# Kernel optimization log

Measured on AMD Instinct MI355X. Metric: run time of the kernel, lower is better.

The kernel has to match this reference:

```python
import jax, jax.numpy as jnp
from jax import lax
import numpy as np

D_MODEL = 1024
BATCH = 8
SEQ = 2048
DEPTH = 2
DEC_BATCH = 128
DEC_SEQ = 4
PAST_LEN = 16384

N_META = 16
CHUNK = 64
N_MIXERS = 4
GROUP_WIDTH = D_MODEL // N_MIXERS
N_HEADS = 4
HEAD_DIM = GROUP_WIDTH // N_HEADS
GLA_DK = HEAD_DIM // 2
GLA_RANK = 16
GLA_GATE_NORM = 16.0
CONV_W = 4
D_FF = -((-8 * D_MODEL) // (3 * 256)) * 256
ALPHA = (2 * DEPTH) ** 0.25
BETA = (8 * DEPTH) ** -0.25
RET_THETA_BASE = 10000.0
LN_EPS = 1e-5
NORM_EPS = 1e-6
GATE_CLAMP = 1e-6
IN_SPLITS = (GROUP_WIDTH, GROUP_WIDTH, GROUP_WIDTH, N_HEADS, N_HEADS, GROUP_WIDTH,
             GROUP_WIDTH, GROUP_WIDTH, GROUP_WIDTH, GROUP_WIDTH,
             N_HEADS * GLA_DK, N_HEADS * GLA_DK, GROUP_WIDTH, GLA_RANK, GROUP_WIDTH,
             GROUP_WIDTH, GROUP_WIDTH, GROUP_WIDTH, GROUP_WIDTH)
VALUE_SPLITS = (2, 8, 12, 17)
D_IN = sum(IN_SPLITS)


def _layer_norm(x, g, b):
    xf = x.astype(jnp.float32)
    mu = jnp.mean(xf, -1, keepdims=True)
    var = jnp.mean(jnp.square(xf - mu), -1, keepdims=True)
    return ((xf - mu) * lax.rsqrt(var + LN_EPS) * g + b).astype(x.dtype)


def _head_rms(o, g):
    o = o * lax.rsqrt(jnp.mean(jnp.square(o), -1, keepdims=True) + NORM_EPS)
    return o.reshape(o.shape[:2] + (-1,)) * g


def _head_group_norm(o, g):
    mu = jnp.mean(o, -1, keepdims=True)
    var = jnp.mean(jnp.square(o - mu), -1, keepdims=True)
    o = (o - mu) * lax.rsqrt(var + LN_EPS)
    return o.reshape(o.shape[:2] + (-1,)) * g


def _l2norm(x):
    x = x.astype(jnp.float32)
    return x * lax.rsqrt(jnp.sum(jnp.square(x), -1, keepdims=True) + NORM_EPS)


def _masked_exp(diff, mask):
    return jnp.where(mask, jnp.exp(jnp.where(mask, diff, 0.0)), 0.0)


def _rope(x, pos):
    half = x.shape[-1] // 2
    inv = 1.0 / (RET_THETA_BASE ** jnp.linspace(0.0, 1.0, half, dtype=jnp.float32))
    ang = pos[:, None] * inv[None, :]
    cos = jnp.cos(ang)[None, :, None, :]
    sin = jnp.sin(ang)[None, :, None, :]
    x1, x2 = x[..., :half], x[..., half:]
    return jnp.concatenate([x1 * cos - x2 * sin, x1 * sin + x2 * cos], -1)


def _gla_chunk(s, inp):
    q, k, v, g = (a.astype(jnp.float32) for a in inp)
    c = q.shape[1]
    b = jnp.cumsum(g, axis=1)
    incl = jnp.tril(jnp.ones((c, c), bool))[None, :, :, None, None]
    diff = b[:, :, None] - b[:, None, :]
    dec = _masked_exp(diff, incl)
    att = jnp.einsum('bthk,bshk,btshk->bhts', q, k, dec)
    o = (jnp.einsum('bthk,bhkv->bthv', q * jnp.exp(b), s)
         + jnp.einsum('bhts,bshv->bthv', att, v))
    b_last = b[:, -1]
    s_new = (jnp.exp(b_last)[..., None] * s
             + jnp.einsum('bshk,bshv->bhkv', k * jnp.exp(b_last[:, None] - b), v))
    return s_new, o


def _delta_chunk(s, inp):
    q, k, v, beta, g = (a.astype(jnp.float32) for a in inp)
    c = q.shape[1]
    b = jnp.cumsum(g, axis=1)
    incl = jnp.tril(jnp.ones((c, c), bool))
    strict = jnp.tril(jnp.ones((c, c), bool), -1)
    diff = (b[:, :, None] - b[:, None, :]).transpose(0, 3, 1, 2)
    dec = _masked_exp(diff, incl[None, None])
    kk = jnp.einsum('bthk,bshk->bhts', k, k)
    qk = jnp.einsum('bthk,bshk->bhts', q, k)
    a_mat = jnp.where(strict, beta.transpose(0, 2, 1)[..., None] * dec * kk, 0.0)
    gam = jnp.exp(b)
    rhs = (beta[..., None] * (v - gam[..., None] * jnp.einsum('bthk,bhkv->bthv', k, s))).transpose(0, 2, 1, 3)
    u = lax.linalg.triangular_solve(a_mat + jnp.eye(c, dtype=jnp.float32), rhs,
                                    left_side=True, lower=True, unit_diagonal=True)
    o = (gam[..., None] * jnp.einsum('bthk,bhkv->bthv', q, s)
         + jnp.einsum('bhts,bhsv->bthv', dec * qk, u))
    b_last = b[:, -1]
    s_new = (jnp.exp(b_last)[..., None, None] * s
             + jnp.einsum('bshk,bhsv->bhkv', k * jnp.exp(b_last[:, None] - b)[..., None], u))
    return s_new, o


def _segmented(step, s0, xs, lead, chunk):
    s = s0.astype(jnp.float32)
    outs = []
    if lead > 0:
        s, o = step(s, tuple(a[:, :lead] for a in xs))
        outs.append(o)
        xs = tuple(a[:, lead:] for a in xs)
    bsz, t = xs[0].shape[:2]
    n = t // chunk
    blocks = tuple(jnp.moveaxis(a.reshape((bsz, n, chunk) + a.shape[2:]), 1, 0) for a in xs)
    s, o = lax.scan(step, s, blocks)
    outs.append(jnp.moveaxis(o, 0, 1).reshape((bsz, t) + o.shape[3:]))
    return s.astype(s0.dtype), jnp.concatenate(outs, axis=1)


def _mixers(h, conv_buf, s_delta, s_hgrn, s_gla, s_ret, pos, lead, chunk, lb,
            w_in, conv_w, a_log, dt_bias, delta_g, hgrn_g, gla_wg, gla_bg, gla_g, ret_g, w_out):
    bsz, t, _ = h.shape
    f32 = jnp.float32
    heads = lambda a: a.reshape(bsz, t, N_HEADS, -1)
    silu = jax.nn.silu
    proj = h @ w_in
    (a_q, a_k, a_v, a_beta, a_alpha, a_gate, b_q, b_f, b_i, b_gate,
     c_q, c_k, c_v, c_lr, c_gate, d_q, d_k, d_v, d_gate) = jnp.split(
        proj, np.cumsum(IN_SPLITS)[:-1].tolist(), axis=-1)

    conv_in = jnp.concatenate([conv_buf.astype(proj.dtype),
                               jnp.concatenate([a_q, a_k, a_v], -1)], axis=1)
    new_conv = conv_in[:, conv_in.shape[1] - (CONV_W - 1):]
    conv_out = silu(sum(conv_in[:, j:j + t] * conv_w[j] for j in range(CONV_W)))
    aq, ak, av = jnp.split(conv_out, 3, axis=-1)
    aq = _l2norm(heads(aq)) * HEAD_DIM ** -0.5
    ak = _l2norm(heads(ak))
    beta = jax.nn.sigmoid(a_beta.astype(f32))
    log_alpha = -jnp.exp(a_log.astype(f32)) * jax.nn.softplus(a_alpha.astype(f32) + dt_bias)
    s_a, o_a = _segmented(_delta_chunk, s_delta, (aq, ak, heads(av), beta, log_alpha), lead, chunk)
    o_a = _head_rms(o_a, delta_g) * silu(a_gate.astype(f32))

    z = heads(b_f).astype(f32)
    lbh = lb.reshape(N_HEADS, HEAD_DIM).astype(f32)
    b_k = (1.0 - lbh) * jax.nn.sigmoid(-z)
    log_f = jnp.log1p(-jnp.clip(b_k, 0.0, 1.0 - GATE_CLAMP))
    s_b, o_b = _segmented(_gla_chunk, s_hgrn, (silu(heads(b_q)), b_k, heads(b_i), log_f), lead, chunk)
    o_b = _head_rms(o_b, hgrn_g) * silu(b_gate.astype(f32))

    c_logg = jax.nn.log_sigmoid((c_lr @ gla_wg + gla_bg).astype(f32)) / GLA_GATE_NORM
    s_c, o_c = _segmented(_gla_chunk, s_gla,
                          (heads(c_q) * GLA_DK ** -0.5, heads(c_k), heads(c_v), heads(c_logg)),
                          lead, chunk)
    o_c = _head_rms(o_c, gla_g) * silu(c_gate.astype(f32))

    dq = _rope(heads(d_q).astype(f32), pos)
    dk = _rope(heads(d_k).astype(f32), pos) * HEAD_DIM ** -0.5
    log_gamma = jnp.log1p(-jnp.exp2(-5.0 - jnp.arange(N_HEADS, dtype=f32)))
    d_logg = jnp.broadcast_to(log_gamma[:, None], dq.shape)
    s_d, o_d = _segmented(_gla_chunk, s_ret, (dq, dk, heads(d_v), d_logg), lead, chunk)
    o_d = _head_group_norm(o_d, ret_g) * silu(d_gate.astype(f32))

    o = jnp.concatenate([o_a, o_b, o_c, o_d], -1).astype(h.dtype) @ w_out
    return o, new_conv, s_a, s_b, s_c, s_d


def _trunk(x, conv_bufs, s_delta, s_hgrn, s_gla, s_ret, pos, lead, chunk, lb,
           w_in, conv_w, delta_a_log, delta_dt_bias, delta_norm_g, hgrn_norm_g,
           gla_w_gate, gla_b_gate, gla_norm_g, ret_norm_g, w_out, ln1_g, ln1_b,
           w_ffn_gate, w_ffn_up, w_ffn_down, ln2_g, ln2_b):
    new = ([], [], [], [], [])
    for l in range(DEPTH):
        m, *st = _mixers(x, conv_bufs[l], s_delta[l], s_hgrn[l], s_gla[l], s_ret[l], pos, lead, chunk,
                         lb[l], w_in[l], conv_w[l], delta_a_log[l], delta_dt_bias[l], delta_norm_g[l],
                         hgrn_norm_g[l], gla_w_gate[l], gla_b_gate[l], gla_norm_g[l], ret_norm_g[l],
                         w_out[l])
        for lst, s in zip(new, st):
            lst.append(s)
        x = _layer_norm(ALPHA * x + m, ln1_g[l], ln1_b[l])
        f = (jax.nn.silu(x @ w_ffn_gate[l]) * (x @ w_ffn_up[l])) @ w_ffn_down[l]
        x = _layer_norm(ALPHA * x + f, ln2_g[l], ln2_b[l])
    return (x,) + tuple(jnp.stack(lst) for lst in new)


def setup_inputs(seed: int = 0) -> dict:
    key = jax.random.key(seed)
    ks = jax.random.split(key, 32)
    f32 = jnp.float32
    nrm = lambda k, shape, scale: jax.random.normal(k, shape, f32) * scale
    col_scale = jnp.concatenate([jnp.full((n,), BETA if i in VALUE_SPLITS else 1.0, f32)
                                 for i, n in enumerate(IN_SPLITS)])
    dt = jnp.exp(jax.random.uniform(ks[13], (DEPTH, N_HEADS), f32, np.log(1e-3), np.log(1e-1)))
    return {
        "x_prompt": nrm(ks[0], (BATCH, SEQ, D_MODEL), 1.0),
        "x_sample": nrm(ks[1], (DEC_BATCH, DEC_SEQ, D_MODEL), 1.0),
        "state_delta_conv": nrm(ks[2], (DEPTH, DEC_BATCH, CONV_W - 1, 3 * GROUP_WIDTH), 1.0),
        "state_delta": nrm(ks[3], (DEPTH, DEC_BATCH, N_HEADS, HEAD_DIM, HEAD_DIM), 0.1),
        "state_hgrn": nrm(ks[4], (DEPTH, DEC_BATCH, N_HEADS, HEAD_DIM, HEAD_DIM), 0.5),
        "state_gla": nrm(ks[5], (DEPTH, DEC_BATCH, N_HEADS, GLA_DK, HEAD_DIM), 0.5),
        "state_ret": nrm(ks[6], (DEPTH, DEC_BATCH, N_HEADS, HEAD_DIM, HEAD_DIM), 0.5),
        "meta_tokens": nrm(ks[7], (N_META, D_MODEL), 1.0),
        "emb_ln_g": 1.0 + nrm(ks[8], (D_MODEL,), 0.02),
        "emb_ln_b": nrm(ks[9], (D_MODEL,), 0.02),
        "w_in": nrm(ks[10], (DEPTH, D_MODEL, D_IN), D_MODEL ** -0.5) * col_scale,
        "conv_w": nrm(ks[11], (DEPTH, CONV_W, 3 * GROUP_WIDTH), CONV_W ** -0.5),
        "delta_a_log": jnp.log(jax.random.uniform(ks[12], (DEPTH, N_HEADS), f32, 1.0, 16.0)),
        "delta_dt_bias": dt + jnp.log(-jnp.expm1(-dt)),
        "delta_norm_g": 1.0 + nrm(ks[14], (DEPTH, GROUP_WIDTH), 0.02),
        "hgrn_lb_logits": nrm(ks[15], (DEPTH, GROUP_WIDTH), 1.0),
        "hgrn_norm_g": 1.0 + nrm(ks[16], (DEPTH, GROUP_WIDTH), 0.02),
        "gla_w_gate": nrm(ks[17], (DEPTH, GLA_RANK, N_HEADS * GLA_DK), GLA_RANK ** -0.5),
        "gla_b_gate": nrm(ks[18], (DEPTH, N_HEADS * GLA_DK), 0.1),
        "gla_norm_g": 1.0 + nrm(ks[19], (DEPTH, GROUP_WIDTH), 0.02),
        "ret_norm_g": 1.0 + nrm(ks[20], (DEPTH, GROUP_WIDTH), 0.02),
        "w_out": nrm(ks[21], (DEPTH, N_MIXERS * GROUP_WIDTH, D_MODEL), D_MODEL ** -0.5) * BETA,
        "ln1_g": 1.0 + nrm(ks[22], (DEPTH, D_MODEL), 0.02),
        "ln1_b": nrm(ks[23], (DEPTH, D_MODEL), 0.02),
        "w_ffn_gate": nrm(ks[24], (DEPTH, D_MODEL, D_FF), D_MODEL ** -0.5) * BETA,
# ... rest of the reference not shown
```

## Files before the change

### kernel.hip

```cpp
#include <hip/hip_runtime.h>
#include <hip/hip_cooperative_groups.h>
#include <cstdio>
#include <cstdint>
namespace cg = cooperative_groups;

#ifndef COOP
#define COOP 1
#endif

typedef unsigned short bf16_t;
typedef short bf16x8 __attribute__((ext_vector_type(8)));
typedef float f32x4 __attribute__((ext_vector_type(4)));

constexpr int DM = 1024, NB = 8, TPR = 2064, NSB = 128, TS = 4;
constexpr int MP = NB * TPR;
constexpr int MS = NSB * TS;
constexpr int MT = MP + MS;
constexpr int DIN = 3864, DINP = 3968, DFF = 2816;
constexpr float ALPHA = 1.41421356237309515f;

constexpr size_t SZ_WIN = (size_t)DINP * 1024 * 2, SZ_WOUT = (size_t)1024 * 1024 * 2, SZ_WGU = (size_t)5632 * 1024 * 2, SZ_WDN = (size_t)1024 * 2816 * 2;
constexpr size_t OFF_CS = 0;
constexpr size_t OFF_WIN = 532480;
constexpr size_t OFF_WOUT = OFF_WIN + 2 * SZ_WIN;
constexpr size_t OFF_WGU = OFF_WOUT + 2 * SZ_WOUT;
constexpr size_t OFF_WDN = OFF_WGU + 2 * SZ_WGU;
constexpr size_t OFF_X = OFF_WDN + 2 * SZ_WDN;
constexpr size_t OFF_P = OFF_X + (size_t)MT * 1024 * 4;
constexpr size_t OFF_X1B = OFF_P;
constexpr size_t OFF_H = OFF_P + (size_t)MT * 1024 * 2;
constexpr size_t OFF_BAR = OFF_P + (size_t)MT * DINP * 2;
constexpr int CEN_CNT = 3520, CEN_TAB = 4096, CEN_TAB2 = 8192;
constexpr size_t BAR_BYTES = 12288 * 4;
constexpr size_t WS_NEED = OFF_BAR + BAR_BYTES;
constexpr size_t DOUT_PS = 36000000;

constexpr size_t O_YP = 0, O_YS = 16777216, O_CP = 17301504, O_CS = 17338368, O_DP = 17928192, O_DS = 18190336,
                 O_HP = 22384640, O_HS = 22646784, O_GP = 26841088, O_GS = 26972160, O_RP = 29069312, O_RS = 29331456;

#define GAS __attribute__((address_space(1)))
struct Params {
  const float* in[29];
  float* out;
  unsigned char* ws;
  __device__ __forceinline__ const float* I(int i) const { return (const float*)(const GAS float*)in[i]; }
  __device__ __forceinline__ float* O() const { return (float*)(GAS float*)out; }
  __device__ __forceinline__ unsigned char* W() const { return (unsigned char*)(GAS unsigned char*)ws; }
};

__device__ __forceinline__ unsigned f2bf(float f) {
  unsigned u = __float_as_uint(f);
  u += 0x7fffu + ((u >> 16) & 1u);
  return u >> 16;
}
typedef float f32x2_t __attribute__((ext_vector_type(2)));
typedef __bf16 bf16x2_t __attribute__((ext_vector_type(2)));
__device__ __forceinline__ unsigned pk2(float lo, float hi) { const f32x2_t v = {lo, hi}; const bf16x2_t b = __builtin_convertvector(v, bf16x2_t); return __builtin_bit_cast(unsigned, b); }
__device__ __forceinline__ float bflo(unsigned u) { return __uint_as_float(u << 16); }
__device__ __forceinline__ float bfhi(unsigned u) { return __uint_as_float(u & 0xffff0000u); }
__device__ __forceinline__ void unpack8(const uint4& r, float* x) {
  x[0] = bflo(r.x); x[1] = bfhi(r.x); x[2] = bflo(r.y); x[3] = bfhi(r.y);
  x[4] = bflo(r.z); x[5] = bfhi(r.z); x[6] = bflo(r.w); x[7] = bfhi(r.w);
}
__device__ __forceinline__ float sigmoidf_(float x) { return __builtin_amdgcn_rcpf(1.0f + __expf(-x)); }
__device__ __forceinline__ float siluf_(float x) { return x * __builtin_amdgcn_rcpf(1.0f + __expf(-x)); }
__device__ __forceinline__ float softplusf_(float x) { return fmaxf(x, 0.f) + __logf(1.0f + __expf(-fabsf(x))); }
__device__ __forceinline__ float red8(float x) {
  x += __shfl_xor(x, 1); x += __shfl_xor(x, 2); x += __shfl_xor(x, 4); return x;
}
__device__ __forceinline__ float dpp_x1(float x) {
  return __int_as_float(__builtin_amdgcn_update_dpp(0, __float_as_int(x), 0xB1, 0xF, 0xF, true));
}
__device__ __forceinline__ float dpp_x2(float x) {
  return __int_as_float(__builtin_amdgcn_update_dpp(0, __float_as_int(x), 0x4E, 0xF, 0xF, true));
}
__device__ __forceinline__ float red4(float x) { x += dpp_x1(x); x += dpp_x2(x); return x; }
__device__ __forceinline__ float wave_sum(float x) {
#pragma unroll
  for (int o = 32; o >= 1; o >>= 1) x += __shfl_xor(x, o);
  return x;
}

__device__ __forceinline__ void convert_weights(const Params& p, char* lds, int w0, int w1, int wstep, const int tid) {
  float* tile = (float*)lds;
  for (int w = w0; w < w1; w += wstep) {
    const int l = w / 3360; int r = w % 3360;
    int mat, kt, rt;
    if (r < 992) { mat = 0; kt = r / 62; rt = r % 62; }
    else if (r < 1248) { r -= 992; mat = 1; kt = r / 16; rt = r % 16; }
    else if (r < 2656) { r -= 1248; mat = 2; kt = r / 88; rt = r % 88; }
    else { r -= 2656; mat = 3; kt = r / 16; rt = r % 16; }
    {
      const int r4 = (tid & 15) * 4, R = rt * 64 + r4, kq = tid >> 4;
      const float* src; int ns; bool valid = true;
      if (mat == 0) { src = p.I(10) + (size_t)l * 1024 * DIN + R; ns = DIN; valid = R < DIN; }
      else if (mat == 1) { src = p.I(21) + (size_t)l * 1024 * 1024 + R; ns = 1024; }
      else if (mat == 2) { const int blk = R >> 5, ty = (R >> 4) & 1, hid = blk * 16 + (R & 15);
        src = (ty ? p.I(25) : p.I(24)) + (size_t)l * 1024 * DFF + hid; ns = DFF; }
      else { src = p.I(26) + (size_t)l * DFF * 1024 + R; ns = 1024; }
      f32x4 v[4];
#pragma unroll
      for (int i = 0; i < 4; ++i) v[i] = valid ? *(const f32x4*)(src + (size_t)(kt * 64 + kq + 16 * i) * ns) : (f32x4){0.f, 0.f, 0.f, 0.f};
#pragma unroll
      for (int i = 0; i < 4; ++i) {
        const int k = kq + 16 * i;
        tile[(r4 + 0) * 65 + k] = v[i][0]; tile[(r4 + 1) * 65 + k] = v[i][1]; tile[(r4 + 2) * 65 + k] = v[i][2]; tile[(r4 + 3) * 65 + k] = v[i][3];
      }
    }
    __syncthreads();
    {
      const int rr = tid >> 2, kc = (tid & 3) * 16;
      const int Kd = (mat == 3) ? DFF : 1024;
      bf16_t* base;
      if (mat == 0) base = (bf16_t*)(p.W() + OFF_WIN + l * SZ_WIN);
      else if (mat == 1) base = (bf16_t*)(p.W() + OFF_WOUT + l * SZ_WOUT);
      else if (mat == 2) base = (bf16_t*)(p.W() + OFF_WGU + l * SZ_WGU);
      else base = (bf16_t*)(p.W() + OFF_WDN + l * SZ_WDN);
      bf16_t* dst = base + (size_t)(rt * 64 + rr) * Kd + kt * 64 + kc;
      const float* s = tile + rr * 65 + kc;
      uint4 a, b;
      a.x = pk2(s[0], s[1]); a.y = pk2(s[2], s[3]); a.z = pk2(s[4], s[5]); a.w = pk2(s[6], s[7]);
      b.x = pk2(s[8], s[9]); b.y = pk2(s[10], s[11]); b.z = pk2(s[12], s[13]); b.w = pk2(s[14], s[15]);
      *(uint4*)dst = a; *(uint4*)(dst + 8) = b;
    }
    __syncthreads();
  }
}

__device__ __forceinline__ void ln_row_regs(f32x4 (&v)[4], const float* g, const float* bb, int lane) {
  float s = 0.f;
#pragma unroll
  for (int i = 0; i < 4; ++i) s += (v[i][0] + v[i][1]) + (v[i][2] + v[i][3]);
  const float mu = wave_sum(s) * (1.0f / 1024.0f);
  float q = 0.f;
#pragma unroll
  for (int i = 0; i < 4; ++i) { const f32x4 d = v[i] - mu; q += (d[0] * d[0] + d[1] * d[1]) + (d[2] * d[2] + d[3] * d[3]); }
  const float rs = rsqrtf(wave_sum(q) * (1.0f / 1024.0f) + 1e-5f);
#pragma unroll
  for (int i = 0; i < 4; ++i) {
    const f32x4 gg = *(const f32x4*)(g + lane * 4 + i * 256), b4 = *(const f32x4*)(bb + lane * 4 + i * 256);
    v[i] = (v[i] - mu) * rs * gg + b4;
  }
}

__device__ __forceinline__ void embed_ln(const Params& p, int bid, int nb, const int tid) {
  const int lane = tid & 63, wv = tid >> 6;
  float* X = (float*)(p.W() + OFF_X);
  bf16_t* Xb = (bf16_t*)p.O();
  for (int row = bid * 4 + wv; row < MT; row += nb * 4) {
    const float* src;
    if (row < MP) { const int b = row / TPR, t = row % TPR;
      src = (t < 16) ? p.I(7) + (size_t)t * 1024 : p.I(0) + ((size_t)b * 2048 + (t - 16)) * 1024; }
    else src = p.I(1) + (size_t)(row - MP) * 1024;
    f32x4 v[4];
#pragma unroll
    for (int i = 0; i < 4; ++i) v[i] = *(const f32x4*)(src + lane * 4 + i * 256);
    ln_row_regs(v, p.I(8), p.I(9), lane);
#pragma unroll
    for (int i = 0; i < 4; ++i) {
      *(f32x4*)(X + (size_t)row * 1024 + lane * 4 + i * 256) = v[i];
      uint2 o; o.x = pk2(v[i][0], v[i][1]); o.y = pk2(v[i][2], v[i][3]);
      *(uint2*)(Xb + (size_t)row * 1024 + lane * 4 + i * 256) = o;
    }
  }
}

__device__ __forceinline__ void rope_table(const Params& p, int bid, int nb, const int tid) {
  float2* cs = (float2*)(p.W() + OFF_CS);
  for (int e = bid * 256 + tid; e < 2068 * 32; e += nb * 256) {
    const int idx = e >> 5, i = e & 31;
    const double pos = (idx < 2064) ? (double)idx : (double)(16384 + idx - 2064);
    const double inv = exp(-((double)i / 31.0) * 9.210340371976184);
    const double ang = pos * inv;
    cs[e] = make_float2((float)cos(ang), (float)sin(ang));
  }
}

__device__ __forceinline__ void ln_phase(const Params& p, const float* g, const float* bb, bf16_t* xb, int final_, int bid, int nb, const int tid) {
  const int lane = tid & 63, wv = tid >> 6;
  float* X = (float*)(p.W() + OFF_X);
  for (int row = bid * 4 + wv; row < MT; row += nb * 4) {
    f32x4 v[4];
#pragma unroll
    for (int i = 0; i < 4; ++i) v[i] = *(const f32x4*)(X + (size_t)row * 1024 + lane * 4 + i * 256);
    ln_row_regs(v, g, bb, lane);
    if (!final_) {
#pragma unroll
      for (int i = 0; i < 4; ++i) {
        *(f32x4*)(X + (size_t)row * 1024 + lane * 4 + i * 256) = v[i];
        uint2 o; o.x = pk2(v[i][0], v[i][1]); o.y = pk2(v[i][2], v[i][3]);
        *(uint2*)(xb + (size_t)row * 1024 + lane * 4 + i * 256) = o;
      }
    } else {
      float* dst = nullptr;
      if (row < MP) { const int b = row / TPR, t = row % TPR; if (t >= 16) dst = p.O() + O_YP + ((size_t)b * 2048 + (t - 16)) * 1024; }
      else dst = p.O() + O_YS + (size_t)(row - MP) * 1024;
      if (dst) {
#pragma unroll
        for (int i = 0; i < 4; ++i) *(f32x4*)(dst + lane * 4 + i * 256) = v[i];
      }
    }
  }
}

enum { EPI_BF16 = 0, EPI_RESID = 1, EPI_SWIGLU = 2 };

template <int EPI>
__device__ __forceinline__ void gemm_tile(const bf16_t* __restrict__ A, const int lda, const bf16_t* __restrict__ Bt, const int ldb,
                                          const int K, const int m0, const int n0, void* Cout, const int ldc, char* lds, const int tid) {
  const int wid = tid >> 6, lane = tid & 63, wr = wid >> 1, wc = wid & 1, fr = lane & 15, fq = lane >> 4;
  f32x4 acc[4][4];
#pragma unroll
  for (int m = 0; m < 4; ++m)
#pragma unroll
    for (int n = 0; n < 4; ++n) acc[m][n] = (f32x4){0.f, 0.f, 0.f, 0.f};
  const int nt = K >> 6;
  auto stage = [&](int kt, int buf) {
#pragma unroll
    for (int i = 0; i < 4; ++i) {
      const int off = tid * 16 + i * 4096;
      const int panel = off >> 13, rem = off & 8191, r = rem >> 6, c = (rem & 63) >> 1;
      const bf16_t* ga = A + (size_t)(m0 + r) * lda + kt * 64 + panel * 32 + c;
      const bf16_t* gb = Bt + (size_t)(n0 + r) * ldb + kt * 64 + panel * 32 + c;
      __builtin_amdgcn_global_load_lds((const unsigned*)ga, (__attribute__((address_space(3))) unsigned*)(lds + buf * 32768 + off), 16, 0, 0);
      __builtin_amdgcn_global_load_lds((const unsigned*)gb, (__attribute__((address_space(3))) unsigned*)(lds + buf * 32768 + 16384 + off), 16, 0, 0);
    }
  };
  stage(0, 0);
  for (int kt = 0; kt < nt; ++kt) {
    asm volatile("s_waitcnt vmcnt(0)" ::: "memory");
    __syncthreads();
    if (kt + 1 < nt) stage(kt + 1, (kt + 1) & 1);
    const char* sa = lds + (kt & 1) * 32768;
    const char* sb = sa + 16384;
#pragma unroll
    for (int ks = 0; ks < 2; ++ks) {
      bf16x8 af[4], bfr[4];
#pragma unroll
      for (int m = 0; m < 4; ++m) af[m] = *(const bf16x8*)(sa + ks * 8192 + (wr * 64 + m * 16 + fr) * 64 + fq * 16);
#pragma unroll
      for (int n = 0; n < 4; ++n) bfr[n] = *(const bf16x8*)(sb + ks * 8192 + (wc * 64 + n * 16 + fr) * 64 + fq * 16);
#pragma unroll
      for (int m = 0; m < 4; ++m)
#pragma unroll
        for (int n = 0; n < 4; ++n) acc[m][n] = __builtin_amdgcn_mfma_f32_16x16x32_bf16(bfr[n], af[m], acc[m][n], 0, 0, 0);
    }
  }
#pragma unroll
  for (int m = 0; m < 4; ++m) {
    const int row = m0 + wr * 64 + m * 16 + fr;
    if (EPI == EPI_BF16) {
      bf16_t* C = (bf16_t*)Cout + (size_t)row * ldc + n0 + wc * 64 + fq * 4;
#pragma unroll
      for (int n = 0; n < 4; ++n) { uint2 o; o.x = pk2(acc[m][n][0], acc[m][n][1]); o.y = pk2(acc[m][n][2], acc[m][n][3]); *(uint2*)(C + n * 16) = o; }
    } else if (EPI == EPI_RESID) {
      float* C = (float*)Cout + (size_t)row * ldc + n0 + wc * 64 + fq * 4;
#pragma unroll
      for (int n = 0; n < 4; ++n) { const f32x4 x = *(const f32x4*)(C + n * 16); *(f32x4*)(C + n * 16) = x * ALPHA + acc[m][n]; }
    } else {
      bf16_t* C = (bf16_t*)Cout + (size_t)row * ldc + (n0 >> 1) + wc * 32 + fq * 4;
#pragma unroll
      for (int np = 0; np < 2; ++np) {
        const f32x4 g = acc[m][2 * np], u = acc[m][2 * np + 1];
        uint2 o; o.x = pk2(siluf_(g[0]) * u[0], siluf_(g[1]) * u[1]); o.y = pk2(siluf_(g[2]) * u[2], siluf_(g[3]) * u[3]);
        *(uint2*)(C + np * 16) = o;
      }
    }
  }
}

template <int EPI>
__device__ __forceinline__ void gemm_phase(const bf16_t* A, int lda, const bf16_t* Bt, int ldb, int K, int ntn, void* C, int ldc, char* lds, int bid, int nb, const int tid) {
  constexpr int GM = 8, nM = MT / 128;
  const int ntiles = nM * ntn, nig = GM * ntn;
  const int pos = ((nb & 7) == 0) ? (bid & 7) * (nb >> 3) + (bid >> 3) : bid;
  for (int L = pos; L < ntiles; L += nb) {
    const int gid = L / nig, fm = gid * GM, gsz = min(nM - fm, GM), rem = L - gid * nig;
    const int mt = fm + rem % gsz, nn = rem / gsz;
    gemm_tile<EPI>(A, lda, Bt, ldb, K, mt * 128, nn * 128, C, ldc, lds, tid);
  }
}

#define XB_TMO      128
#define XB_XCNT(j)  (256  + 64 * (j))
#define XB_XSUB(j)  (1280 + 64 * (j))
#define XB_XGEN(j)  (2304 + 64 * (j))
#define XB_TOP      3328
#define XB_TOPGEN   3392
#define XCD_BAR_WORDS 3456
#define XB_SPIN_CAP (1u << 22)
__device__ __forceinline__ unsigned xb_ld(unsigned* p) { return __hip_atomic_load(p, __ATOMIC_RELAXED, __HIP_MEMORY_SCOPE_AGENT); }
__device__ __forceinline__ unsigned xb_add(unsigned* p, unsigned v) { return __hip_atomic_fetch_add(p, v, __ATOMIC_RELAXED, __HIP_MEMORY_SCOPE_AGENT); }
__device__ __forceinline__ unsigned xb_xcc_id() { return (unsigned)__builtin_amdgcn_s_getreg((3 << 11) | 20) & 0xFu; }
#define XB_SPIN(cond, bar) do { unsigned _sp = 0; while (cond) { __builtin_amdgcn_s_sleep(1); \
    if ((++_sp & 255u) == 0u) { if (xb_ld(&(bar)[XB_TMO])) break; if (_sp > XB_SPIN_CAP) { atomicAdd(&(bar)[XB_TMO], 1u); break; } } } } while (0)
struct XcdBarrier { unsigned* bar; unsigned x; unsigned nloc, nx; };
__device__ __forceinline__ void xcd_barrier_complete(unsigned* bar, unsigned x, unsigned G, unsigned& nloc, unsigned& nx) {
  unsigned sum, cnt, mine, sp = 0u;
  for (;;) {
    sum = 0u; cnt = 0u; mine = 0u;
#pragma unroll
    for (unsigned j = 0; j < 16; ++j) { const unsigned c = xb_ld(&bar[XB_XCNT(j)]); sum += c; cnt += (c > 0u) ? 1u : 0u; mine = (j == x) ? c : mine; }
    if (sum == G) break;
    __builtin_amdgcn_s_sleep(1);
    if ((++sp & 255u) == 0u) { if (xb_ld(&bar[XB_TMO])) break; if (sp > XB_SPIN_CAP) { atomicAdd(&bar[XB_TMO], 1u); break; } }
  }
  nloc = mine > 0u ? mine : 1u; nx = cnt > 0u ? cnt : 1u;
}
__device__ __forceinline__ void xcd_barrier(XcdBarrier& b, const int tid, const unsigned G) {
  asm volatile("s_waitcnt vmcnt(0)" ::: "memory");
  __syncthreads();
  if (tid == 0) {
    unsigned* bar = b.bar;
    __builtin_amdgcn_s_waitcnt(0);
    if (b.nloc == 0u) xcd_barrier_complete(bar, b.x, G, b.nloc, b.nx);
    const unsigned nloc = b.nloc, nx = b.nx;
    const unsigned old = xb_add(&bar[XB_XSUB(b.x)], 1u);
    const unsigned gen = old / nloc;
    if (old + 1u == (gen + 1u) * nloc) {
      __builtin_amdgcn_fence(__ATOMIC_RELEASE, "agent");
      asm volatile("s_waitcnt vmcnt(0)" ::: "memory");
      const unsigned og = xb_add(&bar[XB_TOP], 1u);
      const unsigned tg = og / nx;
      if (og + 1u == (tg + 1u) * nx) xb_add(&bar[XB_TOPGEN], 1u);
      else XB_SPIN(xb_ld(&bar[XB_TOPGEN]) == tg, bar);
      __builtin_amdgcn_fence(__ATOMIC_ACQUIRE, "agent");
      xb_add(&bar[XB_XGEN(b.x)], 1u);
      asm volatile("s_waitcnt vmcnt(0)" ::: "memory");
    } else {
      XB_SPIN(xb_ld(&bar[XB_XGEN(b.x)]) == gen, bar);
      __builtin_amdgcn_fence(__ATOMIC_ACQUIRE, "agent");
      asm volatile("s_waitcnt vmcnt(0)" ::: "memory");
    }
  }
  __syncthreads();
}

template <int N, int RS>
__device__ __forceinline__ void convN(const bf16_t* rawb, const float* cwl, int tt, int off, float (&x)[N]) {
#pragma unroll
  for (int i = 0; i < N; ++i) x[i] = 0.f;
#pragma unroll
  for (int j = 0; j < 4; ++j) {
    float xv[N];
    if (N == 8) { const uint4 rv = *(const uint4*)(rawb + (tt + j) * RS + off); unpack8(rv, xv); }
    else if (N == 4) { const uint2 rv = *(const uint2*)(rawb + (tt + j) * RS + off); xv[0] = bflo(rv.x); xv[1] = bfhi(rv.x); xv[2 % N] = bflo(rv.y); xv[3 % N] = bfhi(rv.y); }
    else { const unsigned rv = *(const unsigned*)(rawb + (tt + j) * RS + off); xv[0] = bflo(rv); xv[1] = bfhi(rv); }
#pragma unroll
    for (int i = 0; i < N; ++i) x[i] += cwl[j * RS + off + i] * xv[i];
  }
#pragma unroll
  for (int i = 0; i < N; ++i) asm volatile("" : "+v"(x[i]));
#pragma unroll
  for (int i = 0; i < N; ++i) x[i] = siluf_(x[i]);
}

template <int MIX, int VN>
__device__ __forceinline__ void load_chunk_fn(const unsigned char* ws, const bf16_t* Pb, const int t, const int T, const int h, const int vcol, const int sub, const int posb,
                                              uint4& R0, uint4& R1, uint2& R2, uint4& R4, uint4& R5, unsigned& ex0, unsigned& ex1) {
  if (t < T) {
    const bf16_t* pr = Pb + (size_t)t * DINP;
    const int vbase = (MIX == 0) ? 512 : (MIX == 1) ? 1544 : (MIX == 2) ? 2312 : 3352;
    if (VN == 4) R2 = *(const uint2*)(pr + vbase + h * 64 + vcol);
    else R2.x = *(const unsigned*)(pr + vbase + h * 64 + vcol);
    if (MIX == 0) {
      R0 = *(const uint4*)(pr + 0 + h * 64 + sub * 8); R1 = *(const uint4*)(pr + 256 + h * 64 + sub * 8);
      ex0 = pr[768 + h]; ex1 = pr[772 + h];
    } else if (MIX == 1) {
      R0 = *(const uint4*)(pr + 1032 + h * 64 + sub * 8); R1 = *(const uint4*)(pr + 1288 + h * 64 + sub * 8);
    } else if (MIX == 2) {
      const uint2 q2 = *(const uint2*)(pr + 2056 + h * 32 + sub * 4), k2 = *(const uint2*)(pr + 2184 + h * 32 + sub * 4);
      R0 = make_uint4(q2.x, q2.y, k2.x, k2.y);
      R1 = *(const uint4*)(pr + 2568); R4 = *(const uint4*)(pr + 2576);
    } else {
      const uint2 ql = *(const uint2*)(pr + 2840 + h * 64 + sub * 4), qh = *(const uint2*)(pr + 2840 + h * 64 + 32 + sub * 4);
      const uint2 kl = *(const uint2*)(pr + 3096 + h * 64 + sub * 4), kh = *(const uint2*)(pr + 3096 + h * 64 + 32 + sub * 4);
      R0 = make_uint4(ql.x, ql.y, qh.x, qh.y); R1 = make_uint4(kl.x, kl.y, kh.x, kh.y);
      const uint4* cs = (const uint4*)(ws + OFF_CS + ((size_t)(posb + t) * 32 + sub * 4) * 8);
      R4 = cs[0]; R5 = cs[1];
    }
  }
}

__device__ __forceinline__ float dpp_hm(float x) {
  return __int_as_float(__builtin_amdgcn_update_dpp(0, __float_as_int(x), 0x141, 0xF, 0xF, true));
}
__device__ __forceinline__ float dpp_rm(float x) {
  return __int_as_float(__builtin_amdgcn_update_dpp(0, __float_as_int(x), 0x140, 0xF, 0xF, true));
}
__device__ __forceinline__ float red8d(float x) { x += dpp_x1(x); x += dpp_x2(x); x += dpp_hm(x); return x; }
template <int KG> __device__ __forceinline__ float redKG(float x) { x = red8d(x); if (KG == 16) x += dpp_rm(x); return x; }

template <int MIX, int KPL>
struct StepIn { float q[KPL], k[KPL], d[KPL]; float v, a, be, qk; };

template <int MIX, int KPL>
__device__ __forceinline__ void load_step(const float* qkdv, const float* scal, int t, int kg, int col, StepIn<MIX, KPL>& s) {
  const float* base = qkdv + t * 256;
#pragma unroll
  for (int i = 0; i < KPL; i += 4) {
    const f32x4 a = *(const f32x4*)(base + kg * KPL + i), b = *(const f32x4*)(base + 64 + kg * KPL + i);
    s.q[i] = a[0]; s.q[i + 1] = a[1]; s.q[i + 2] = a[2]; s.q[i + 3] = a[3];
    s.k[i] = b[0]; s.k[i + 1] = b[1]; s.k[i + 2] = b[2]; s.k[i + 3] = b[3];
    if (MIX == 1 || MIX == 2) { const f32x4 d = *(const f32x4*)(base + 128 + kg * KPL + i); s.d[i] = d[0]; s.d[i + 1] = d[1]; s.d[i + 2] = d[2]; s.d[i + 3] = d[3]; }
  }
  s.v = base[192 + col];
  if (MIX == 0) { const f32x4 c = *(const f32x4*)(scal + t * 4); s.a = c[0]; s.be = c[1]; s.qk = c[2]; }
}

template <int MIX, int KPL, int KG>
__device__ __forceinline__ float do_step(const StepIn<MIX, KPL>& s, float (&S)[KPL], const float gam) {
  if (MIX == 0) {
    float kS0 = 0.f, kS1 = 0.f, qS0 = 0.f, qS1 = 0.f;
#pragma unroll
    for (int i = 0; i < KPL; i += 2) { kS0 += s.k[i] * S[i]; kS1 += s.k[i + 1] * S[i + 1]; qS0 += s.q[i] * S[i]; qS1 += s.q[i + 1] * S[i + 1]; }
    const float kS = redKG<KG>(kS0 + kS1), qS = redKG<KG>(qS0 + qS1);
    const float w = s.be * (s.v - s.a * kS);
#pragma unroll
    for (int i = 0; i < KPL; ++i) S[i] = s.a * S[i] + s.k[i] * w;
    return s.a * qS + s.qk * w;
  } else {
    float o0 = 0.f, o1 = 0.f;
#pragma unroll
    for (int i = 0; i < KPL; i += 2) {
      const float d0 = (MIX == 3) ? gam : s.d[i], d1 = (MIX == 3) ? gam : s.d[i + 1];
      S[i] = d0 * S[i] + s.k[i] * s.v; S[i + 1] = d1 * S[i + 1] + s.k[i + 1] * s.v;
      o0 += s.q[i] * S[i]; o1 += s.q[i + 1] * S[i + 1];
    }
    return redKG<KG>(o0 + o1);
  }
}

template <int MIX>
__device__ __forceinline__ void scan_part(const Params& p, const int layer, const int smp, const int b0, const int bstep, const int bend, const int h, const int part, char* lds, const int tid) {
  constexpr int DK = (MIX == 2) ? 32 : 64;
  constexpr int NS = (MIX == 0) ? 4 : 2;
  constexpr int CW = 64 / NS;
  constexpr int CPW = CW / 4;
  constexpr int KG = 64 / CPW;
  constexpr int KPL = DK / KG;
  constexpr int VN = CW / 8;
  constexpr int RS = 128 + CW;
  float* qkdv = (float*)lds;
  float* obuf = (float*)(lds + 32768);
  float* scal = (float*)(lds + 36864);
  bf16_t* rawb = (bf16_t*)(lds + 37376);
  float* cwl = (float*)(lds + 48576);
  float* wgl = (float*)(lds + 37376);

  const int lane = tid & 63, wv = tid >> 6;
  const int tt = tid >> 3, sub = tid & 7;
  const int col = wv * CPW + lane / KG, kg = lane % KG;
  const int T = smp ? 4 : TPR;
  const int nBatch = smp ? NSB : NB;
  const int posb = smp ? 2064 : 0;
  const int vcol = part * CW + sub * VN;
  __syncthreads();
  float c8[8];
  float Aexp = 0.f, dtb = 0.f, gam = 0.f;
  if (MIX == 0) {
    Aexp = __expf(p.I(12)[layer * 4 + h]); dtb = p.I(13)[layer * 4 + h];
    for (int e = tid; e < 4 * RS; e += 256) { const int j = e / RS, r = e % RS;
      const int cc = (r < 64) ? (h * 64 + r) : (r < 128) ? (256 + h * 64 + r - 64) : (512 + h * 64 + part * CW + r - 128);
      cwl[e] = p.I(11)[(size_t)(layer * 4 + j) * 768 + cc]; }
  } else if (MIX == 1) {
#pragma unroll
    for (int i = 0; i < 8; ++i) {
      const int d = h * 64 + sub * 8 + i;
      c8[i] = (layer == 0) ? 1.0f : sigmoidf_(p.I(15)[d] - p.I(15)[256 + d]);
    }
  } else if (MIX == 2) {
    for (int e = tid; e < 512; e += 256) { const int r = e >> 5, j = e & 31; wgl[e] = p.I(17)[(size_t)(layer * 16 + r) * 128 + h * 32 + j]; }
#pragma unroll
    for (int i = 0; i < 4; ++i) c8[i] = p.I(18)[layer * 128 + h * 32 + sub * 4 + i];
  } else {
    gam = 1.0f - exp2f(-5.0f - (float)h);
  }
  for (int b = b0; b < bend; b += bstep) {
  const int row0 = smp ? MP + b * 4 : b * TPR;
  const bf16_t* Pb = (const bf16_t*)(p.W() + OFF_P) + (size_t)row0 * DINP;
  bf16_t* Ob = (bf16_t*)p.O() + (size_t)row0 * 1024 + MIX * 256 + h * 64 + part * CW;
  float* PS = (float*)((unsigned char*)p.O() + DOUT_PS) + (size_t)row0 * 128 + (MIX * 4 + h) * 8 + part * 2;
  uint4 R0 = make_uint4(0, 0, 0, 0), R1 = R0, R4 = R0, R5 = R0; uint2 R2 = make_uint2(0, 0); unsigned ex0 = 0, ex1 = 0;
  load_chunk_fn<MIX, VN>(p.W(), Pb, tt, T, h, vcol, sub, posb, R0, R1, R2, R4, R5, ex0, ex1);
  float S[KPL];
  if (smp) {
    const float* sin_ = p.I(3 + MIX) + ((size_t)(layer * NSB + b) * 4 + h) * DK * 64 + part * CW;
#pragma unroll
    for (int i = 0; i < KPL; ++i) S[i] = sin_[(kg * KPL + i) * 64 + col];
  } else {
#pragma unroll
    for (int i = 0; i < KPL; ++i) S[i] = 0.f;
  }
  if (MIX == 0) {
    for (int e = tid; e < 3 * RS; e += 256) { const int j = e / RS, r = e % RS;
      const int cc = (r < 64) ? (h * 64 + r) : (r < 128) ? (256 + h * 64 + r - 64) : (512 + h * 64 + part * CW + r - 128);
      float v = 0.f; if (smp) v = p.I(2)[((size_t)(layer * NSB + b) * 3 + j) * 768 + cc];
      rawb[e] = (bf16_t)f2bf(v); }
  }
  __syncthreads();

  int ntok_last = 0;
  for (int t0 = 0; t0 < T; t0 += 32) {
    const int ntok = min(32, T - t0);
    ntok_last = ntok;
    const bool valid = tt < ntok;
    float* dst = qkdv + tt * 256;
    if (MIX != 0 && valid) {
      if (VN == 4) *(f32x4*)(dst + 192 + sub * 4) = (f32x4){bflo(R2.x), bfhi(R2.x), bflo(R2.y), bfhi(R2.y)};
      else *(float2*)(dst + 192 + sub * 2) = make_float2(bflo(R2.x), bfhi(R2.x));
    }
    if (MIX == 0) {
      if (valid) {
        *(uint4*)(rawb + (3 + tt) * RS + 0 + sub * 8) = R0;
        *(uint4*)(rawb + (3 + tt) * RS + 64 + sub * 8) = R1;
        if (VN == 4) *(uint2*)(rawb + (3 + tt) * RS + 128 + sub * 4) = R2;
        else *(unsigned*)(rawb + (3 + tt) * RS + 128 + sub * 2) = R2.x;
      }
      __syncthreads();
      if (valid) {
        float xq[8], xk[8], xv[VN];
        convN<8, RS>(rawb, cwl, tt, sub * 8, xq);
        convN<8, RS>(rawb, cwl, tt, 64 + sub * 8, xk);
        convN<VN, RS>(rawb, cwl, tt, 128 + sub * VN, xv);
#pragma unroll
        for (int i = 0; i < VN; ++i) dst[192 + sub * VN + i] = xv[i];
        float ssq = 0.f, ssk = 0.f;
#pragma unroll
        for (int i = 0; i < 8; ++i) { ssq += xq[i] * xq[i]; ssk += xk[i] * xk[i]; }
        ssq = red8d(ssq); ssk = red8d(ssk);
        const float rq = rsqrtf(ssq + 1e-6f) * 0.125f, rk = rsqrtf(ssk + 1e-6f);
        float qk = 0.f;
#pragma unroll
        for (int i = 0; i < 8; ++i) { xq[i] *= rq; xk[i] *= rk; qk += xq[i] * xk[i]; }
        qk = red8d(qk);
        *(f32x4*)(dst + sub * 8) = (f32x4){xq[0], xq[1], xq[2], xq[3]}; *(f32x4*)(dst + sub * 8 + 4) = (f32x4){xq[4], xq[5], xq[6], xq[7]};
        *(f32x4*)(dst + 64 + sub * 8) = (f32x4){xk[0], xk[1], xk[2], xk[3]}; *(f32x4*)(dst + 64 + sub * 8 + 4) = (f32x4){xk[4], xk[5], xk[6], xk[7]};
        if (sub == 0) {
          const float be = sigmoidf_(bflo(ex0)), al = bflo(ex1);
          const float a = __expf(-Aexp * softplusf_(al + dtb));
          *(f32x4*)(scal + tt * 4) = (f32x4){a, be, qk, 0.f};
        }
      }
    } else if (MIX == 1) {
      if (valid) {
        float q[8], z[8]; unpack8(R0, q); unpack8(R1, z);
        float kk[8], dd[8];
#pragma unroll
        for (int i = 0; i < 8; ++i) { q[i] = siluf_(q[i]); kk[i] = c8[i] * sigmoidf_(-z[i]); dd[i] = 1.0f - fminf(kk[i], 1.0f - 1e-6f); }
        *(f32x4*)(dst + sub * 8) = (f32x4){q[0], q[1], q[2], q[3]}; *(f32x4*)(dst + sub * 8 + 4) = (f32x4){q[4], q[5], q[6], q[7]};
        *(f32x4*)(dst + 64 + sub * 8) = (f32x4){kk[0], kk[1], kk[2], kk[3]}; *(f32x4*)(dst + 64 + sub * 8 + 4) = (f32x4){kk[4], kk[5], kk[6], kk[7]};
        *(f32x4*)(dst + 128 + sub * 8) = (f32x4){dd[0], dd[1], dd[2], dd[3]}; *(f32x4*)(dst + 128 + sub * 8 + 4) = (f32x4){dd[4], dd[5], dd[6], dd[7]};
      }
    } else if (MIX == 2) {
      if (valid) {
        float lr[16]; unpack8(R1, lr); unpack8(R4, lr + 8);
        const float q0 = bflo(R0.x), q1 = bfhi(R0.x), q2 = bflo(R0.y), q3 = bfhi(R0.y);
        const float k0 = bflo(R0.z), k1 = bfhi(R0.z), k2 = bflo(R0.w), k3 = bfhi(R0.w);
        const float sc = 0.17677669529663687f;
        f32x4 xg = (f32x4){c8[0], c8[1], c8[2], c8[3]};
#pragma unroll
        for (int r = 0; r < 16; ++r) xg += lr[r] * *(const f32x4*)(wgl + r * 32 + sub * 4);
        f32x4 dd;
#pragma unroll
        for (int i = 0; i < 4; ++i) { const float ls = fminf(xg[i], 0.f) - __logf(1.0f + __expf(-fabsf(xg[i]))); dd[i] = __expf(ls * 0.0625f); }
        *(f32x4*)(dst + sub * 4) = (f32x4){q0 * sc, q1 * sc, q2 * sc, q3 * sc};
        *(f32x4*)(dst + 64 + sub * 4) = (f32x4){k0, k1, k2, k3};
        *(f32x4*)(dst + 128 + sub * 4) = dd;
      }
    } else {
      if (valid) {
        const float ql[4] = {bflo(R0.x), bfhi(R0.x), bflo(R0.y), bfhi(R0.y)}, qh[4] = {bflo(R0.z), bfhi(R0.z), bflo(R0.w), bfhi(R0.w)};
        const float kl[4] = {bflo(R1.x), bfhi(R1.x), bflo(R1.y), bfhi(R1.y)}, kh[4] = {bflo(R1.z), bfhi(R1.z), bflo(R1.w), bfhi(R1.w)};
        const float cc[4] = {__uint_as_float(R4.x), __uint_as_float(R4.z), __uint_as_float(R5.x), __uint_as_float(R5.z)};
        const float sn[4] = {__uint_as_float(R4.y), __uint_as_float(R4.w), __uint_as_float(R5.y), __uint_as_float(R5.w)};
        f32x4 qa, qb, ka, kb;
#pragma unroll
        for (int i = 0; i < 4; ++i) {
          qa[i] = ql[i] * cc[i] - qh[i] * sn[i]; qb[i] = ql[i] * sn[i] + qh[i] * cc[i];
          ka[i] = (kl[i] * cc[i] - kh[i] * sn[i]) * 0.125f; kb[i] = (kl[i] * sn[i] + kh[i] * cc[i]) * 0.125f;
        }
// ... 208 lines not shown
```

Measured before the change: 2.484 ms.

## Permute weight columns for 16-byte GEMM epilogue stores and batch residual loads

Weight conversion now permutes output columns of the input projection and the interleaved gate/up FFN matrix, so each lane's MFMA accumulators map to 8 contiguous output columns. That lets the bf16 and SwiGLU epilogues issue 16-byte stores instead of 8-byte ones. The residual epilogue loads all 16 input vectors before writing, so the loads can overlap. Non-bf16 GEMM phases drop the XCD-swizzled grouped tile order in favour of plain row-major tile order. Downstream consumers must stay consistent with the permuted column layout, and the extra live registers in the residual path may raise register pressure.

```diff
diff --git a/kernel.hip b/kernel.hip
--- a/kernel.hip
+++ b/kernel.hip
@@ -93,9 +93,10 @@
     {
       const int r4 = (tid & 15) * 4, R = rt * 64 + r4, kq = tid >> 4;
       const float* src; int ns; bool valid = true;
-      if (mat == 0) { src = p.I(10) + (size_t)l * 1024 * DIN + R; ns = DIN; valid = R < DIN; }
+      if (mat == 0) { const int rho = R & 31, scol = (R & ~31) + 8 * ((rho & 15) >> 2) + 4 * (rho >> 4) + (rho & 3);
+        src = p.I(10) + (size_t)l * 1024 * DIN + scol; ns = DIN; valid = scol < DIN; }
       else if (mat == 1) { src = p.I(21) + (size_t)l * 1024 * 1024 + R; ns = 1024; }
-      else if (mat == 2) { const int blk = R >> 5, ty = (R >> 4) & 1, hid = blk * 16 + (R & 15);
+      else if (mat == 2) { const int q = R & 63, f = q >> 4, i = q & 15, ty = f & 1, hid = (R >> 6) * 32 + 8 * (i >> 2) + 4 * (f >> 1) + (i & 3);
         src = (ty ? p.I(25) : p.I(24)) + (size_t)l * 1024 * DFF + hid; ns = DFF; }
       else { src = p.I(26) + (size_t)l * DFF * 1024 + R; ns = 1024; }
       f32x4 v[4];
@@ -246,37 +247,53 @@
         for (int n = 0; n < 4; ++n) acc[m][n] = __builtin_amdgcn_mfma_f32_16x16x32_bf16(bfr[n], af[m], acc[m][n], 0, 0, 0);
     }
   }
+  if (EPI == EPI_RESID) {
+    float* C0 = (float*)Cout + (size_t)(m0 + wr * 64 + fr) * ldc + n0 + wc * 64 + fq * 4;
+    f32x4 xin[4][4];
+#pragma unroll
+    for (int m = 0; m < 4; ++m)
+#pragma unroll
+      for (int n = 0; n < 4; ++n) xin[m][n] = *(const f32x4*)(C0 + (size_t)m * 16 * ldc + n * 16);
+#pragma unroll
+    for (int m = 0; m < 4; ++m)
+#pragma unroll
+      for (int n = 0; n < 4; ++n) asm volatile("" : "+v"(xin[m][n]));
+#pragma unroll
+    for (int m = 0; m < 4; ++m)
+#pragma unroll
+      for (int n = 0; n < 4; ++n) *(f32x4*)(C0 + (size_t)m * 16 * ldc + n * 16) = xin[m][n] * ALPHA + acc[m][n];
+    return;
+  }
 #pragma unroll
   for (int m = 0; m < 4; ++m) {
     const int row = m0 + wr * 64 + m * 16 + fr;
     if (EPI == EPI_BF16) {
-      bf16_t* C = (bf16_t*)Cout + (size_t)row * ldc + n0 + wc * 64 + fq * 4;
-#pragma unroll
-      for (int n = 0; n < 4; ++n) { uint2 o; o.x = pk2(acc[m][n][0], acc[m][n][1]); o.y = pk2(acc[m][n][2], acc[m][n][3]); *(uint2*)(C + n * 16) = o; }
+      bf16_t* C = (bf16_t*)Cout + (size_t)row * ldc + n0 + wc * 64 + fq * 8;
+#pragma unroll
+      for (int pq = 0; pq < 2; ++pq) { uint4 o; o.x = pk2(acc[m][2 * pq][0], acc[m][2 * pq][1]); o.y = pk2(acc[m][2 * pq][2], acc[m][2 * pq][3]);
+        o.z = pk2(acc[m][2 * pq + 1][0], acc[m][2 * pq + 1][1]); o.w = pk2(acc[m][2 * pq + 1][2], acc[m][2 * pq + 1][3]); *(uint4*)(C + pq * 32) = o; }
     } else if (EPI == EPI_RESID) {
       float* C = (float*)Cout + (size_t)row * ldc + n0 + wc * 64 + fq * 4;
 #pragma unroll
       for (int n = 0; n < 4; ++n) { const f32x4 x = *(const f32x4*)(C + n * 16); *(f32x4*)(C + n * 16) = x * ALPHA + acc[m][n]; }
     } else {
-      bf16_t* C = (bf16_t*)Cout + (size_t)row * ldc + (n0 >> 1) + wc * 32 + fq * 4;
-#pragma unroll
-      for (int np = 0; np < 2; ++np) {
-        const f32x4 g = acc[m][2 * np], u = acc[m][2 * np + 1];
-        uint2 o; o.x = pk2(siluf_(g[0]) * u[0], siluf_(g[1]) * u[1]); o.y = pk2(siluf_(g[2]) * u[2], siluf_(g[3]) * u[3]);
-        *(uint2*)(C + np * 16) = o;
-      }
-    }
-  }
-}
-
+      bf16_t* C = (bf16_t*)Cout + (size_t)row * ldc + (n0 >> 1) + wc * 32 + fq * 8;
+      const f32x4 g0 = acc[m][0], u0 = acc[m][1], g1 = acc[m][2], u1 = acc[m][3];
+      uint4 o; o.x = pk2(siluf_(g0[0]) * u0[0], siluf_(g0[1]) * u0[1]); o.y = pk2(siluf_(g0[2]) * u0[2], siluf_(g0[3]) * u0[3]);
+      o.z = pk2(siluf_(g1[0]) * u1[0], siluf_(g1[1]) * u1[1]); o.w = pk2(siluf_(g1[2]) * u1[2], siluf_(g1[3]) * u1[3]);
+      *(uint4*)C = o;
+    }
+  }
+}
 template <int EPI>
 __device__ __forceinline__ void gemm_phase(const bf16_t* A, int lda, const bf16_t* Bt, int ldb, int K, int ntn, void* C, int ldc, char* lds, int bid, int nb, const int tid) {
   constexpr int GM = 8, nM = MT / 128;
   const int ntiles = nM * ntn, nig = GM * ntn;
-  const int pos = ((nb & 7) == 0) ? (bid & 7) * (nb >> 3) + (bid >> 3) : bid;
+  const int pos = (EPI == EPI_BF16 && (nb & 7) == 0) ? (bid & 7) * (nb >> 3) + (bid >> 3) : bid;
   for (int L = pos; L < ntiles; L += nb) {
-    const int gid = L / nig, fm = gid * GM, gsz = min(nM - fm, GM), rem = L - gid * nig;
-    const int mt = fm + rem % gsz, nn = rem / gsz;
+    int mt, nn;
+    if (EPI != EPI_BF16) { mt = L / ntn; nn = L % ntn; }
+    else { const int gid = L / nig, fm = gid * GM, gsz = min(nM - fm, GM), rem = L - gid * nig; mt = fm + rem % gsz; nn = rem / gsz; }
     gemm_tile<EPI>(A, lda, Bt, ldb, K, mt * 128, nn * 128, C, ldc, lds, tid);
   }
 }
```

Measured after the change: 2.378 ms. -4.3%, faster.
